# Optimization experiments

Hardware: AMD Instinct MI355X
Metric: run time of the kernel (lower is better)

## Reference

```python
import math
import jax, jax.numpy as jnp
from jax import lax
import numpy as np

D_MODEL = 1024
BATCH = 8
SEQ = 4096
DEPTH = 2

DN_HEADS = 8
DN_HEAD_DIM = 128
DN_WIDTH = DN_HEADS * DN_HEAD_DIM
DN_CONV = 4
DN_CHUNK = 64
DA_HEADS = 12
DA_HEAD_DIM = 64
DA_WIDTH = DA_HEADS * DA_HEAD_DIM
DA_PATTERNS = ((128, 1), (512, 4), (2048, 16))
DA_BLOCK = 128
ALIBI_MAX_EXP = 8.0
D_FF = 2816
MACARON_WEIGHT = 0.5
NORM_EPS = 1e-6
N_ADA = 9
IN_SPLITS = (3 * DN_WIDTH, DN_WIDTH, DN_HEADS, DN_HEADS,
             DA_WIDTH, DA_WIDTH, DA_WIDTH, D_MODEL, D_MODEL)
IN_COLS = 3 * DN_WIDTH + DN_WIDTH + 2 * DN_HEADS + 3 * DA_WIDTH + 2 * D_MODEL


def rmsnorm(x, g):
    xf = x.astype(jnp.float32)
    y = xf * lax.rsqrt(jnp.mean(xf * xf, axis=-1, keepdims=True) + NORM_EPS)
    return (y * g.astype(jnp.float32)).astype(x.dtype)


def l2norm(x):
    xf = x.astype(jnp.float32)
    return xf * lax.rsqrt(jnp.sum(xf * xf, axis=-1, keepdims=True) + NORM_EPS)


def modulate(x, shift, scale):
    return x * (1.0 + scale[:, None, :]) + shift[:, None, :]


def swiglu(x, w_gate, w_up, w_down):
    return (jax.nn.silu(x @ w_gate) * (x @ w_up)) @ w_down


def causal_depthwise_conv(x, w):
    K = w.shape[0]
    S = x.shape[1]
    xp = jnp.pad(x, ((0, 0), (K - 1, 0), (0, 0)))
    y = xp[:, 0:S] * w[0]
    for j in range(1, K):
        y = y + xp[:, j:j + S] * w[j]
    return y


def gated_delta_rule(q, k, v, g, beta):
    B, S, H, dk = q.shape
    dv = v.shape[-1]
    C = DN_CHUNK
    N = S // C
    f32 = jnp.float32

    def chunks(t):
        t = t.astype(f32).reshape((B, N, C, H) + t.shape[3:])
        return t.transpose((1, 0, 3, 2) + tuple(range(4, t.ndim)))

    qc, kc, vc = chunks(q), chunks(k), chunks(v)
    gc = jnp.cumsum(chunks(g), axis=-1)
    bc = chunks(beta)
    kb = kc * bc[..., None]
    vb = vc * bc[..., None]
    incl = jnp.tril(jnp.ones((C, C), dtype=bool))
    strict = jnp.tril(jnp.ones((C, C), dtype=bool), -1)
    decay = jnp.exp(jnp.where(incl, gc[..., :, None] - gc[..., None, :], -jnp.inf))
    m = jnp.where(strict, jnp.einsum('nbhid,nbhjd->nbhij', kb, kc) * decay, 0.0)
    a = m + jnp.eye(C, dtype=f32)
    u_c = lax.linalg.triangular_solve(a, vb, left_side=True, lower=True, unit_diagonal=True)
    w_c = lax.linalg.triangular_solve(a, kb * jnp.exp(gc)[..., None], left_side=True,
                                      lower=True, unit_diagonal=True)
    qk = jnp.einsum('nbhid,nbhjd->nbhij', qc, kc) * decay

    def step(state, xs):
        q_i, k_i, u_i, w_i, g_i, qk_i = xs
        v_new = u_i - jnp.einsum('bhcd,bhde->bhce', w_i, state)
        o_i = (jnp.einsum('bhcd,bhde->bhce', q_i * jnp.exp(g_i)[..., None], state)
               + jnp.einsum('bhij,bhje->bhie', qk_i, v_new))
        g_last = g_i[..., -1]
        state = (state * jnp.exp(g_last)[..., None, None]
                 + jnp.einsum('bhcd,bhce->bhde',
                              k_i * jnp.exp(g_last[..., None] - g_i)[..., None], v_new))
        return state, o_i

    state0 = jnp.zeros((B, H, dk, dv), f32)
    _, o = lax.scan(step, state0, (qc, kc, u_c, w_c, gc, qk))
    return o.transpose(1, 0, 3, 2, 4).reshape(B, S, H, dv)


def dilated_window_branch(q, k, v, slopes, window, dilation):
    B, S, H, dh = q.shape
    r = dilation
    n = S // r
    span = window // r
    nb = -(-n // DA_BLOCK)
    n_pad = nb * DA_BLOCK
    z = B * r

    def to_sub(t):
        t = t.reshape(B, n, r, H, dh).transpose(0, 2, 1, 3, 4).reshape(z, n, H, dh)
        return jnp.pad(t, ((0, 0), (0, n_pad - n), (0, 0), (0, 0)))

    def band(t):
        tp = jnp.pad(t, ((0, 0), (DA_BLOCK, 0), (0, 0), (0, 0)))
        prev = tp[:, :n_pad].reshape(z, nb, DA_BLOCK, H, dh)
        cur = t.reshape(z, nb, DA_BLOCK, H, dh)
        return jnp.concatenate([prev, cur], axis=2)

    qs, ks, vs = to_sub(q), to_sub(k), to_sub(v)
    qb = qs.reshape(z, nb, DA_BLOCK, H, dh)
    kb, vb = band(ks), band(vs)
    s = jnp.einsum('znqhd,znkhd->znhqk', qb, kb).astype(jnp.float32) * (dh ** -0.5)
    qi = jnp.arange(DA_BLOCK)[:, None]
    ki = jnp.arange(2 * DA_BLOCK)[None, :]
    dist = qi + DA_BLOCK - ki
    key_pos = jnp.arange(nb)[:, None, None] * DA_BLOCK + ki[None] - DA_BLOCK
    valid = (dist[None] >= 0) & (dist[None] <= span) & (key_pos >= 0)
    bias = -slopes[:, None, None] * (dist * r).astype(jnp.float32)[None]
    s = jnp.where(valid[None, :, None], s + bias[None, None], -jnp.inf)
    mx = jnp.max(s, axis=-1, keepdims=True)
    p = jnp.exp(s - mx)
    l = jnp.sum(p, axis=-1, keepdims=True)
    o = jnp.einsum('znhqk,znkhd->znqhd', (p / l).astype(v.dtype), vb).astype(jnp.float32)
    lse = (mx + jnp.log(l))[..., 0]
    o = o.reshape(z, n_pad, H, dh)[:, :n].reshape(B, r, n, H, dh)
    o = o.transpose(0, 2, 1, 3, 4).reshape(B, S, H, dh)
    lse = lse.transpose(0, 1, 3, 2).reshape(z, n_pad, H)[:, :n].reshape(B, r, n, H)
    lse = lse.transpose(0, 2, 1, 3).reshape(B, S, H)
    return o, lse


def hybrid_mixer(u, w_in, conv_w, a_log, dt_bias, dn_norm, w_a, w_b, w_o):
    B, S, _ = u.shape
    proj = u @ w_in
    idx = np.cumsum(IN_SPLITS)[:-1].tolist()
    dn_qkv, dn_z, dn_b, dn_a, da_q, da_k, da_v, gate_a, gate_b = jnp.split(proj, idx, axis=-1)

    qkv = jax.nn.silu(causal_depthwise_conv(dn_qkv, conv_w))
    q, k, v = jnp.split(qkv, 3, axis=-1)
    q = l2norm(q.reshape(B, S, DN_HEADS, DN_HEAD_DIM)) * (DN_HEAD_DIM ** -0.5)
    k = l2norm(k.reshape(B, S, DN_HEADS, DN_HEAD_DIM))
    v = v.reshape(B, S, DN_HEADS, DN_HEAD_DIM)
    beta = jax.nn.sigmoid(dn_b.astype(jnp.float32))
    g = -jnp.exp(a_log.astype(jnp.float32)) * jax.nn.softplus(
        dn_a.astype(jnp.float32) + dt_bias.astype(jnp.float32))
    o_a = gated_delta_rule(q, k, v, g, beta).astype(u.dtype)
    o_a = rmsnorm(o_a, dn_norm) * jax.nn.silu(dn_z.reshape(B, S, DN_HEADS, DN_HEAD_DIM))
    y_a = o_a.reshape(B, S, DN_WIDTH) @ w_a

    qd = da_q.reshape(B, S, DA_HEADS, DA_HEAD_DIM)
    kd = da_k.reshape(B, S, DA_HEADS, DA_HEAD_DIM)
    vd = da_v.reshape(B, S, DA_HEADS, DA_HEAD_DIM)
    slopes = 2.0 ** (-ALIBI_MAX_EXP * jnp.arange(1, DA_HEADS + 1, dtype=jnp.float32) / DA_HEADS)
    outs, lses = [], []
    for window, dilation in DA_PATTERNS:
        o_p, lse_p = dilated_window_branch(qd, kd, vd, slopes, window, dilation)
        outs.append(o_p)
        lses.append(lse_p)
    wts = jax.nn.softmax(jnp.stack(lses, axis=0), axis=0)
    o_b = jnp.sum(wts[..., None] * jnp.stack(outs, axis=0), axis=0).astype(u.dtype)
    y_b = o_b.reshape(B, S, DA_WIDTH) @ w_b

    merged = jax.nn.sigmoid(gate_a) * y_a + jax.nn.sigmoid(gate_b) * y_b
    return merged @ w_o


def setup_inputs(seed: int = 0) -> dict:
    key = jax.random.key(seed)
    ks = jax.random.split(key, 24)
    f32 = jnp.float32
    D = D_MODEL

    def nrm(k, shape, scale):
        return jax.random.normal(k, shape, f32) * scale

    x = nrm(ks[0], (BATCH, SEQ, D), 1.0)
    c = nrm(ks[1], (BATCH, D), 1.0)
    ada_w = nrm(ks[2], (DEPTH, D, N_ADA * D), 0.5 * D ** -0.5)
    ada_b = nrm(ks[3], (DEPTH, N_ADA * D), 0.02)
    ln_ffn1 = 1.0 + nrm(ks[4], (DEPTH, D), 0.02)
    ln_mix = 1.0 + nrm(ks[5], (DEPTH, D), 0.02)
    ln_ffn2 = 1.0 + nrm(ks[6], (DEPTH, D), 0.02)
    ffn1_wg = nrm(ks[7], (DEPTH, D, D_FF), D ** -0.5)
    ffn1_wu = nrm(ks[8], (DEPTH, D, D_FF), D ** -0.5)
    ffn1_wd = nrm(ks[9], (DEPTH, D_FF, D), D_FF ** -0.5)
    w_in = nrm(ks[10], (DEPTH, D, IN_COLS), D ** -0.5)
    conv_w = nrm(ks[11], (DEPTH, DN_CONV, 3 * DN_WIDTH), DN_CONV ** -0.5)
    a_log = jnp.log(jax.random.uniform(ks[12], (DEPTH, DN_HEADS), f32, 1.0, 16.0))
    dt = jnp.exp(jax.random.uniform(ks[13], (DEPTH, DN_HEADS), f32,
                                    math.log(1e-3), math.log(1e-1)))
    dt_bias = dt + jnp.log(-jnp.expm1(-dt))
    dn_norm = 1.0 + nrm(ks[14], (DEPTH, DN_HEAD_DIM), 0.02)
    w_a = nrm(ks[15], (DEPTH, DN_WIDTH, D), DN_WIDTH ** -0.5)
    w_b = nrm(ks[16], (DEPTH, DA_WIDTH, D), DA_WIDTH ** -0.5)
    w_o = nrm(ks[17], (DEPTH, D, D), D ** -0.5)
    ffn2_wg = nrm(ks[18], (DEPTH, D, D_FF), D ** -0.5)
    ffn2_wu = nrm(ks[19], (DEPTH, D, D_FF), D ** -0.5)
    ffn2_wd = nrm(ks[20], (DEPTH, D_FF, D), D_FF ** -0.5)
    final_norm = 1.0 + nrm(ks[21], (D,), 0.02)
    return {"x": x, "c": c, "ada_w": ada_w, "ada_b": ada_b,
            "ln_ffn1": ln_ffn1, "ln_mix": ln_mix, "ln_ffn2": ln_ffn2,
            "ffn1_wg": ffn1_wg, "ffn1_wu": ffn1_wu, "ffn1_wd": ffn1_wd,
            "w_in": w_in, "conv_w": conv_w, "a_log": a_log, "dt_bias": dt_bias,
            "dn_norm": dn_norm, "w_a": w_a, "w_b": w_b, "w_o": w_o,
            "ffn2_wg": ffn2_wg, "ffn2_wu": ffn2_wu, "ffn2_wd": ffn2_wd,
            "final_norm": final_norm}


def reference(x, c, ada_w, ada_b, ln_ffn1, ln_mix, ln_ffn2, ffn1_wg, ffn1_wu, ffn1_wd,
              w_in, conv_w, a_log, dt_bias, dn_norm, w_a, w_b, w_o,
              ffn2_wg, ffn2_wu, ffn2_wd, final_norm):
    h = x
    c_act = jax.nn.silu(c)
    for l in range(DEPTH):
        mod = c_act @ ada_w[l] + ada_b[l]
        (sh1, sc1, gt1, sh2, sc2, gt2, sh3, sc3, gt3) = jnp.split(mod, N_ADA, axis=-1)
        f = swiglu(modulate(rmsnorm(h, ln_ffn1[l]), sh1, sc1), ffn1_wg[l], ffn1_wu[l], ffn1_wd[l])
        h = h + MACARON_WEIGHT * gt1[:, None, :] * f
        u = modulate(rmsnorm(h, ln_mix[l]), sh2, sc2)
        m = hybrid_mixer(u, w_in[l], conv_w[l], a_log[l], dt_bias[l], dn_norm[l],
                         w_a[l], w_b[l], w_o[l])
        h = h + gt2[:, None, :] * m
        f = swiglu(modulate(rmsnorm(h, ln_ffn2[l]), sh3, sc3), ffn2_wg[l], ffn2_wu[l], ffn2_wd[l])
        h = h + MACARON_WEIGHT * gt3[:, None, :] * f
    return rmsnorm(h, final_norm)
```

## Files before the change

kernel.hip:

```cpp
#include <hip/hip_runtime.h>
#include <hip/hip_cooperative_groups.h>
#include <cstdio>
namespace cg = cooperative_groups;

typedef _Float16 h16;
typedef _Float16 h16x2 __attribute__((ext_vector_type(2)));
typedef _Float16 h16x4 __attribute__((ext_vector_type(4)));
typedef _Float16 h16x8 __attribute__((ext_vector_type(8)));
typedef float f32x4 __attribute__((ext_vector_type(4)));
#define LAS __attribute__((address_space(3)))
#define GAS __attribute__((address_space(1)))
template <class T> __device__ __forceinline__ T gld(const T* p) { return *(const GAS T*)p; }
template <class T> __device__ __forceinline__ void gst(T* p, T v) { *(GAS T*)p = v; }

constexpr int M_TOK = 32768, DM = 1024, FF = 2816, SEQ = 4096;
constexpr size_t MiB = 1024ull * 1024ull;
constexpr size_t R0 = 0;
constexpr size_t R1 = 256 * MiB;
constexpr size_t R2 = 320 * MiB;
constexpr size_t R3 = 368 * MiB;
constexpr size_t R4 = 496 * MiB;
constexpr size_t R3_T = R3, R3_QK = R3 + 32 * MiB, R3_HALO = R3 + 64 * MiB, R3_WDN = R3 + 74 * MiB, R3_WDA = R3 + 83 * MiB;
constexpr size_t R3_W1 = R3, R3_W2 = R3 + 12 * MiB;
constexpr size_t KiB = 1024ull;
// ... 459 lines not shown
    if (row0 < M_TOK) FIN_LOAD(vc, row0);
    for (; row0 < M_TOK; row0 += stride) {
        if (row0 + stride < M_TOK) FIN_LOAD(vn, row0 + stride);
#pragma unroll
        for (int u = 0; u < 2; ++u) {
            const int row = row0 + u * half;
            if (row < M_TOK) {
                float x[16]; float ss = 0.f;
#pragma unroll
                for (int e = 0; e < 8; ++e) { x[e] = (float)vc[u][0][e]; x[8 + e] = (float)vc[u][1][e]; }
#pragma unroll
                for (int e = 0; e < 16; ++e) ss += x[e] * x[e];
                ss = wave_sum(ss, lane);
                const float rstd = rsqrtf(ss * (1.0f / 1024.0f) + 1e-6f);
#pragma unroll
                for (int i = 0; i < 4; ++i) {
                    f32x4 o;
#pragma unroll
                    for (int j = 0; j < 4; ++j) o[j] = x[4 * i + j] * rstd * gv[i][j];
                    gst((f32x4*)(outp + (unsigned)row * DM + 16 * lane + 4 * i), o);
                }
            }
        }
#pragma unroll
        for (int u = 0; u < 2; ++u) { vc[u][0] = vn[u][0]; vc[u][1] = vn[u][1]; }
    }
#undef FIN_LOAD
}

__device__ __forceinline__ void phase_attn(const h16* Pda, h16* ob, float* lse, int pat, unsigned char* ldsb) {
    int tid = threadIdx.x; LAUNDER_V(tid); int bid = blockIdx.x; LAUNDER_S(bid);
    const int lane = tid & 63, w = __builtin_amdgcn_readfirstlane(tid >> 6), fr = lane & 15, g = lane >> 4;
    const int r = (pat == 0) ? 1 : (pat == 1 ? 4 : 16);
    const int nbk2 = 16 / r;
    h16* Ks = (h16*)ldsb;
    h16* Vs = Ks + 384 * 72;
    h16* Qs = Vs + 384 * 72;
    h16x8 pk[6], pv[6], pq[4];
#define ATT_MAP(v_) ((((v_) & 7) * 192) + ((v_) >> 3))
#define ATT_LOAD(vitem_) do { const int item_ = ATT_MAP(vitem_); const int b_ = (item_) / 192, rem_ = (item_) % 192, h_ = rem_ / 16, rest_ = rem_ % 16, p_ = rest_ / nbk2, nbA_ = 2 * (rest_ % nbk2); \
        int tl_ = tid; LAUNDER_V(tl_); const h16* base_ = Pda + (unsigned)b_ * SEQ * 2304 + h_ * 64; \
        _Pragma("unroll") for (int it = 0; it < 6; ++it) { const int c = tl_ + 512 * it, j = c >> 3, part = c & 7, s = 128 * (nbA_ - 1) + j; \
            pk[it] = (h16x8){0, 0, 0, 0, 0, 0, 0, 0}; pv[it] = pk[it]; \
            if (s >= 0) { const h16* rowp = base_ + (unsigned)(p_ + r * s) * 2304 + part * 8; pk[it] = gld((const h16x8*)(rowp + 768)); pv[it] = gld((const h16x8*)(rowp + 1536)); } } \
        _Pragma("unroll") for (int it = 0; it < 4; ++it) { const int c = tl_ + 512 * it, i = c >> 3, part = c & 7, s = 128 * nbA_ + i; \
            pq[it] = gld((const h16x8*)(base_ + (unsigned)(p_ + r * s) * 2304 + part * 8)); } } while (0)
    const int G_ = (int)gridDim.x;
    if (bid < 1536) ATT_LOAD(bid);
    for (int item = bid; item < 1536; item += G_) {
        {
        {
        const int mitem = ATT_MAP(item);
        const int b = mitem / 192, rem = mitem % 192, h = rem / 16, rest = rem % 16;
        const int p = rest / nbk2, nbA = 2 * (rest % nbk2);
#pragma unroll
        for (int it = 0; it < 6; ++it) {
            const int c = tid + 512 * it, j = c >> 3, part = c & 7;
            *(h16x8*)(Ks + j * 72 + part * 8) = pk[it];
            *(h16x8*)(Vs + j * 72 + part * 8) = pv[it];
        }
#pragma unroll
        for (int it = 0; it < 4; ++it) {
            const int c = tid + 512 * it, i = c >> 3, part = c & 7;
            *(h16x8*)(Qs + i * 72 + part * 8) = pq[it] * (h16)0.18033688f;
        }
        LDS_BARRIER();
        if (item + G_ < 1536) ATT_LOAD(item + G_);
#pragma unroll
        for (int qb = 0; qb < 2; ++qb) {
        const int nb = nbA + qb;
        const h16* Kb = Ks + 128 * qb * 72; const h16* Vb = Vs + 128 * qb * 72; const h16* Qb = Qs + 128 * qb * 72;
        float lp_pre = 0.f; h16x4 prev_pre[4];
#pragma unroll
        for (int dt = 0; dt < 4; ++dt) prev_pre[dt] = (h16x4){0, 0, 0, 0};
        if (pat > 0) {
            const unsigned tok_ = (unsigned)b * SEQ + p + r * (128 * nb + 16 * w + fr);
            lp_pre = gld(lse + tok_ * 12 + h);
#pragma unroll
            for (int dt = 0; dt < 4; ++dt) prev_pre[dt] = gld((const h16x4*)(ob + tok_ * 768 + h * 64 + 4 * g + 16 * dt));
        }
        const float slope = __builtin_amdgcn_exp2f(-8.0f * (float)(h + 1) / 12.0f);
        const float sr = slope * (float)r * 1.4426950408889634f;
        h16x8 qf[2];
#pragma unroll
        for (int kk = 0; kk < 2; ++kk) qf[kk] = *(const h16x8*)(Qb + (16 * w + fr) * 72 + 32 * kk + 8 * g);
        float sc[9][4];
        float mx = -1e30f;
        const int iq = 16 * w + fr;
        float brg[4];
#pragma unroll
        for (int rg = 0; rg < 4; ++rg) brg[rg] = -sr * (float)(fr + 128 - 4 * g - rg);
#pragma unroll
        for (int tt = 0; tt < 9; ++tt) {
            const int jt = w + tt;
            const bool tile_ok = (jt <= 15) && (nb > 0 || jt >= 8);
            if (tile_ok) {
                f32x4 acc = {0.f, 0.f, 0.f, 0.f};
#pragma unroll
                for (int kk = 0; kk < 2; ++kk) { const h16x8 kf = *(const h16x8*)(Kb + (16 * jt + fr) * 72 + 32 * kk + 8 * g); acc = MFMA16(kf, qf[kk], acc); }
                const float bt = sr * (float)(16 * tt);
#pragma unroll
                for (int rg = 0; rg < 4; ++rg) {
                    float sv = acc[rg] + (brg[rg] + bt);
                    if (tt == 0) sv = (4 * g + rg >= fr) ? sv : -1e30f;
                    if (tt == 8) sv = (4 * g + rg <= fr) ? sv : -1e30f;
                    sc[tt][rg] = sv; mx = fmaxf(mx, sv);
                }
            } else {
#pragma unroll
                for (int rg = 0; rg < 4; ++rg) sc[tt][rg] = -1e30f;
            }
        }
        mx = fmaxf(mx, shx(mx, 16, lane)); mx = fmaxf(mx, shx(mx, 32, lane));
        float lsum = 0.f;
#pragma unroll
        for (int tt = 0; tt < 9; ++tt)
#pragma unroll
            for (int rg = 0; rg < 4; ++rg) { const float pv = __builtin_amdgcn_exp2f(sc[tt][rg] - mx); sc[tt][rg] = pv; lsum += pv; }
        lsum += shx(lsum, 16, lane); lsum += shx(lsum, 32, lane);
        f32x4 o[4];
#pragma unroll
        for (int dt = 0; dt < 4; ++dt) o[dt] = (f32x4){0.f, 0.f, 0.f, 0.f};
#pragma unroll
        for (int kk2 = 0; kk2 < 5; ++kk2) {
            const int ta = 2 * kk2, tb = 2 * kk2 + 1;
            h16x8 pf;
#pragma unroll
            for (int rg = 0; rg < 4; ++rg) { pf[rg] = (h16)sc[ta][rg]; pf[4 + rg] = (tb <= 8) ? (h16)sc[tb < 9 ? tb : 8][rg] : (h16)0.f; }
            const int ja = (w + ta) < 15 ? (w + ta) : 15, jb = (w + tb) < 15 ? (w + tb) : 15;
#pragma unroll
            for (int dt = 0; dt < 4; ++dt) {
                const h16x4 va = tr_read4(Vb + (16 * ja + 4 * g + (fr >> 2)) * 72 + 16 * dt + 4 * (fr & 3));
                const h16x4 vb = tr_read4(Vb + (16 * jb + 4 * g + (fr >> 2)) * 72 + 16 * dt + 4 * (fr & 3));
                o[dt] = MFMA16(cat8(va, vb), pf, o[dt]);
            }
        }
        {
            const int t = p + r * (128 * nb + iq);
            const unsigned tok = (unsigned)b * SEQ + t;
            const float inv = 1.0f / lsum, lse_p = (mx + __builtin_amdgcn_logf(lsum)) * 0.6931471805599453f;
            float w1 = 0.f, w2 = inv, lse_new = lse_p;
            if (pat > 0) {
                const float lp = lp_pre, m2 = fmaxf(lp, lse_p), e1 = fexp(lp - m2), e2 = fexp(lse_p - m2), den = e1 + e2;
                w1 = e1 / den; w2 = e2 * inv / den; lse_new = m2 + flog(den);
            }
            h16* op = ob + tok * 768 + h * 64 + 4 * g;
#pragma unroll
            for (int dt = 0; dt < 4; ++dt) {
                h16x4 prev = {0, 0, 0, 0};
                if (pat > 0) prev = prev_pre[dt];
                h16x4 res;
#pragma unroll
                for (int rg = 0; rg < 4; ++rg) res[rg] = (h16)(w1 * (float)prev[rg] + w2 * o[dt][rg]);
                gst((h16x4*)(op + 16 * dt), res);
            }
            if (pat < 2 && g == 0) gst(lse + tok * 12 + h, lse_new);
        }
        }
        LDS_BARRIER();
        }
    }
    }
#undef ATT_LOAD
#undef ATT_MAP
}

__device__ __forceinline__ void phase_halo(const h16* Pdn, h16* halo) {
    const int total = 8 * 64 * 3 * 384;
    int tid = threadIdx.x; LAUNDER_V(tid); int bid = blockIdx.x; LAUNDER_S(bid);
    for (int c = bid * 512 + tid; c < total; c += gridDim.x * 512) {
        const int part = c % 384, e = (c / 384) % 3, bn = c / (384 * 3), n = bn & 63, b = bn >> 6;
        if (n == 0) continue;
        *(h16x8*)(halo + ((unsigned)bn * 3 + e) * 3072 + part * 8) = *(const h16x8*)(Pdn + ((unsigned)b * SEQ + 64 * n - 3 + e) * 4096 + part * 8);
    }
}

__device__ __forceinline__ void phase_dnprep(h16* Pdn, const h16* halo, const float* bd, const float* convw, const float* a_log, const float* dt_bias,
                             h16* Tg, h16* qkg, float* gcg, float* betag, LAS unsigned char* ldsl, unsigned char* ldsb) {
    int bid = blockIdx.x; LAUNDER_S(bid);
    const int w = __builtin_amdgcn_readfirstlane((int)threadIdx.x >> 6);
    constexpr int RP = 384;
    constexpr int RAWB = 67 * RP * 2;
    h16* qn = (h16*)(ldsb + 2 * RAWB);
    h16* kn = qn + 64 * 136;
    float* Mm = (float*)(kn + 64 * 136);
    float* cw = Mm + 64 * 68;
    float* gcs = cw + 4 * 384;
    float* bts = gcs + 64;
    float cv[4] = {0.f, 0.f, 0.f, 0.f}, pbr = 0.f, par_ = 0.f;
#define PREP_FETCH(item_, buf_) do { const int b_ = (item_) >> 9, h_ = ((item_) >> 6) & 7, n_ = (item_) & 63; int t_ = threadIdx.x; LAUNDER_V(t_); const int ln_ = t_ & 63; const unsigned tok0_ = (unsigned)b_ * SEQ + 64 * n_; \
        _Pragma("unroll") for (int it = 0; it < 7; ++it) { const int blk = w + 8 * it; if (blk < 51) { const int L = blk * 1024 + ln_ * 16, row = L / 768, q = (L - row * 768) >> 4; \
            const int coff_ = (q >> 4) * 1024 + h_ * 128 + (q & 15) * 8; \
            const h16* src = (row >= 3) ? Pdn + (tok0_ + row - 3) * 4096 + coff_ : halo + ((unsigned)(b_ * 64 + n_) * 3 + row) * 3072 + coff_; \
            if (L < RAWB && (row >= 3 || n_ > 0)) __builtin_amdgcn_global_load_lds((const unsigned*)src, (LAS unsigned*)(ldsl + (buf_) * RAWB + blk * 1024), 16, 0, 0); } } \
        _Pragma("unroll") for (int j = 0; j < 4; ++j) { if (t_ < 384) cv[j] = gld(convw + j * 3072 + (t_ >> 7) * 1024 + h_ * 128 + (t_ & 127)); } \
        if (w == 0) { pbr = gld(bd + (tok0_ + ln_) * 16 + h_); par_ = gld(bd + (tok0_ + ln_) * 16 + 8 + h_); } } while (0)
    if (bid < 4096) PREP_FETCH(bid, 0);
    int cur = 0;
    for (int item = bid; item < 4096; item += gridDim.x, cur ^= 1) {
        const int b = item >> 9, h = (item >> 6) & 7, n = item & 63;
        int tl = threadIdx.x; LAUNDER_V(tl);
        const int lane = tl & 63, fr = lane & 15, g = lane >> 4;
        const unsigned tok0 = (unsigned)b * SEQ + 64 * n;
        const unsigned bh0 = (unsigned)(b * 8 + h) * SEQ + 64 * n;
        h16* raw = (h16*)(ldsb + cur * RAWB);
        float* X = (float*)raw;
        float* Zs = X + 64 * 68;
        asm volatile("s_waitcnt vmcnt(0)" ::: "memory");
        if (n == 0 && tl < 144) { int z0 = 0; LAUNDER_V(z0); const float zf = __int_as_float(z0); *(f32x4*)(raw + tl * 8) = (f32x4){zf, zf, zf, zf}; }
#pragma unroll
        for (int j = 0; j < 4; ++j) if (tl < 384) cw[j * 384 + tl] = cv[j];
        if (w == 0) {
            const float br = pbr, ar = par_;
            const float beta = 1.0f / (1.0f + fexp(-br));
            const float xs = ar + dt_bias[h];
            const float sp = (xs > 20.f) ? xs : flog(1.0f + fexp(xs));
            float gg = -fexp(a_log[h]) * sp;
#pragma unroll
            for (int o = 1; o < 64; o <<= 1) { const float t = __int_as_float(__builtin_amdgcn_ds_bpermute(((lane >= o) ? (lane - o) : lane) << 2, __float_as_int(gg))); if (lane >= o) gg += t; }
            gcs[lane] = gg; bts[lane] = beta; gst(gcg + bh0 + lane, gg); gst(betag + bh0 + lane, beta);
        }
        LDS_BARRIER();
        if (item + (int)gridDim.x < 4096) PREP_FETCH(item + (int)gridDim.x, cur ^ 1);
        {
            const int rr = lane >> 3, cp = lane & 7, i = 8 * w + rr;
            h16* gp = Pdn + (tok0 + i) * 4096 + h * 128 + 16 * cp;
            const float bt_i = bts[i];
#pragma unroll
            for (int seg = 0; seg < 3; ++seg) {
                float y[16];
#pragma unroll
                for (int e = 0; e < 16; ++e) y[e] = 0.f;
#pragma unroll
                for (int j = 0; j < 4; ++j) {
                    const h16x8 x0 = *(const h16x8*)(raw + (i + j) * RP + seg * 128 + 16 * cp), x1 = *(const h16x8*)(raw + (i + j) * RP + seg * 128 + 16 * cp + 8);
                    const f32x4* cwp = (const f32x4*)(cw + j * 384 + seg * 128 + 16 * cp);
                    const f32x4 c0 = cwp[0], c1 = cwp[1], c2 = cwp[2], c3 = cwp[3];
#pragma unroll
                    for (int e = 0; e < 4; ++e) {
                        y[e] += c0[e] * (float)x0[e]; y[4 + e] += c1[e] * (float)x0[4 + e];
                        y[8 + e] += c2[e] * (float)x1[e]; y[12 + e] += c3[e] * (float)x1[4 + e];
                    }
                }
#pragma unroll
                for (int e = 0; e < 16; ++e) y[e] = silu_f(y[e]);
                float scl = bt_i;
                if (seg < 2) {
                    float ss = 0.f;
#pragma unroll
                    for (int e = 0; e < 16; ++e) ss += y[e] * y[e];
                    ss += shx(ss, 1, lane); ss += shx(ss, 2, lane); ss += shx(ss, 4, lane);
                    scl = rsqrtf(ss + 1e-6f) * (seg == 0 ? 0.08838834764831845f : 1.0f);
                }
                h16x8 o0, o1;
#pragma unroll
                for (int e = 0; e < 8; ++e) { o0[e] = (h16)(y[e] * scl); o1[e] = (h16)(y[8 + e] * scl); }
                if (seg == 0) { *(h16x8*)(qn + i * 136 + 16 * cp) = o0; *(h16x8*)(qn + i * 136 + 16 * cp + 8) = o1; }
                if (seg == 1) { *(h16x8*)(kn + i * 136 + 16 * cp) = o0; *(h16x8*)(kn + i * 136 + 16 * cp + 8) = o1; }
                gst((h16x8*)(gp + seg * 1024), o0); gst((h16x8*)(gp + seg * 1024 + 8), o1);
            }
        }
        LDS_BARRIER();
#pragma unroll
        for (int idx0 = 0; idx0 < 4; ++idx0) {
            const int idx = w + 8 * idx0;
            const int isqk = idx >> 4, ti = (idx >> 2) & 3, tj = idx & 3;
            f32x4 acc = {0.f, 0.f, 0.f, 0.f};
            if (tj <= ti) {
                const h16* As = isqk ? qn : kn;
#pragma unroll
                for (int kk = 0; kk < 4; ++kk) {
                    const h16x8 a = *(const h16x8*)(As + (16 * ti + fr) * 136 + 32 * kk + 8 * g);
                    const h16x8 bb = *(const h16x8*)(kn + (16 * tj + fr) * 136 + 32 * kk + 8 * g);
                    acc = MFMA16(a, bb, acc);
                }
            }
#pragma unroll
            for (int rg = 0; rg < 4; ++rg) {
                const int i = 16 * ti + 4 * g + rg, j = 16 * tj + fr;
                const float dec = fexp(fminf(gcs[i] - gcs[j], 0.f));
                if (!isqk) Mm[i * 68 + j] = (j < i) ? acc[rg] * bts[i] * dec : 0.f;
                else gst(qkg + (bh0 + i) * 64 + j, (h16)((j <= i) ? acc[rg] * dec : 0.f));
            }
        }
        for (int e = tl; e < 4096; e += 512) { const int r = e >> 6, c = e & 63; if ((c >> 4) > (r >> 4)) X[r * 68 + c] = 0.f; }
        LDS_BARRIER();
        if (w < 4 && lane < 16) {
            const int q = w, c = lane;
            float x[16];
#pragma unroll
            for (int i = 0; i < 16; ++i) {
                float mrow[16];
#pragma unroll
                for (int q4 = 0; q4 < 4; ++q4) { const f32x4 t4 = *(const f32x4*)(Mm + (16 * q + i) * 68 + 16 * q + 4 * q4); mrow[4 * q4] = t4[0]; mrow[4 * q4 + 1] = t4[1]; mrow[4 * q4 + 2] = t4[2]; mrow[4 * q4 + 3] = t4[3]; }
                float sacc = (i == c) ? 1.f : 0.f;
#pragma unroll
                for (int j = 0; j < 16; ++j) if (j < i) sacc -= mrow[j] * x[j];
                x[i] = sacc;
            }
#pragma unroll
            for (int i = 0; i < 16; ++i) X[(16 * q + i) * 68 + 16 * q + c] = x[i];
        }
        LDS_BARRIER();
#pragma unroll 1
        for (int ib = 1; ib < 4; ++ib) {
            const int ncol = 16 * ib;
            for (int e = tl; e < 16 * ncol; e += 512) {
                const int r = e & 15, c = e >> 4;
                float sacc = 0.f;
#pragma unroll 1
                for (int kb = 0; kb < ib; ++kb) {
                    float mv[16], xv[16];
#pragma unroll
                    for (int q4 = 0; q4 < 4; ++q4) { const f32x4 t4 = *(const f32x4*)(Mm + (ncol + r) * 68 + 16 * kb + 4 * q4); mv[4 * q4] = t4[0]; mv[4 * q4 + 1] = t4[1]; mv[4 * q4 + 2] = t4[2]; mv[4 * q4 + 3] = t4[3]; }
#pragma unroll
                    for (int kk = 0; kk < 16; ++kk) xv[kk] = X[(16 * kb + kk) * 68 + c];
#pragma unroll
                    for (int kk = 0; kk < 16; ++kk) sacc += mv[kk] * xv[kk];
                }
                Zs[r * 52 + c] = sacc;
            }
            LDS_BARRIER();
            for (int e = tl; e < 16 * ncol; e += 512) {
                const int r = e & 15, c = e >> 4;
                float tv[16], zv[16];
#pragma unroll
                for (int q4 = 0; q4 < 4; ++q4) { const f32x4 t4 = *(const f32x4*)(X + (ncol + r) * 68 + ncol + 4 * q4); tv[4 * q4] = t4[0]; tv[4 * q4 + 1] = t4[1]; tv[4 * q4 + 2] = t4[2]; tv[4 * q4 + 3] = t4[3]; }
#pragma unroll
                for (int m = 0; m < 16; ++m) zv[m] = Zs[m * 52 + c];
                float sacc = 0.f;
#pragma unroll
                for (int m = 0; m < 16; ++m) sacc += tv[m] * zv[m];
                X[(ncol + r) * 68 + c] = -sacc;
            }
            LDS_BARRIER();
        }
        {
            const int i = tl >> 3, part = tl & 7;
            h16x8 o;
#pragma unroll
            for (int e = 0; e < 8; ++e) o[e] = (h16)X[i * 68 + 8 * part + e];
            gst((h16x8*)(Tg + (bh0 + i) * 64 + 8 * part), o);
        }
        LDS_BARRIER();
    }
#undef PREP_FETCH
}

__device__ __forceinline__ void phase_scan(h16* Pdn, const h16* Tg, const h16* qkg, const float* gcg, const float* betag, unsigned char* ldsb) {
    int tid = threadIdx.x; LAUNDER_V(tid); int bid = blockIdx.x; LAUNDER_S(bid);
    const int lane = tid & 63, w = __builtin_amdgcn_readfirstlane(tid >> 6), fr = lane & 15, g = lane >> 4;
    constexpr int OQ = 0, OK_ = 64 * 136, OT = 2 * 64 * 136, OQK = OT + 64 * 72, OV = OQK + 64 * 72, OSC = OV + 64 * 64, BUFH = OSC + 256;
    if (bid < 128) {
        const int item = bid;
        const int bh = (item & 7) * 8 + (item >> 4), s = (item >> 3) & 1, b = bh >> 3, h = bh & 7;
        f32x4 S[8];
#pragma unroll
        for (int tk = 0; tk < 8; ++tk) S[tk] = (f32x4){0.f, 0.f, 0.f, 0.f};
#define SCAN_LD(n_, R_) do { const unsigned tok0_ = (unsigned)b * SEQ + 64 * (n_), bh0_ = (unsigned)bh * SEQ + 64 * (n_); int lt = tid - 256; LAUNDER_V(lt); \
            _Pragma("unroll") for (int it = 0; it < 4; ++it) { const int c = lt + 256 * it, i = c >> 4, part = c & 15; const h16* rp = Pdn + (tok0_ + i) * 4096 + h * 128 + part * 8; \
                R_[it] = gld((const h16x8*)rp); R_[4 + it] = gld((const h16x8*)(rp + 1024)); } \
            _Pragma("unroll") for (int it = 0; it < 2; ++it) { const int c = lt + 256 * it, i = c >> 3, part = c & 7; \
                R_[8 + it] = gld((const h16x8*)(Tg + (bh0_ + i) * 64 + part * 8)); R_[10 + it] = gld((const h16x8*)(qkg + (bh0_ + i) * 64 + part * 8)); \
                R_[12 + it] = gld((const h16x8*)(Pdn + (tok0_ + i) * 4096 + 2048 + h * 128 + 64 * s + part * 8)); } \
            if (lt < 32) R_[14] = gld((const h16x8*)(((lt < 16) ? gcg : betag) + bh0_ + 4 * (lt & 15))); } while (0)
#define SCAN_ST(buf_, R_) do { h16* B_ = (h16*)ldsb + (buf_) * BUFH; int lt = tid - 256; LAUNDER_V(lt); \
            _Pragma("unroll") for (int it = 0; it < 4; ++it) { const int c = lt + 256 * it, i = c >> 4, part = c & 15; \
                *(h16x8*)(B_ + OQ + i * 136 + part * 8) = R_[it]; *(h16x8*)(B_ + OK_ + i * 136 + part * 8) = R_[4 + it]; } \
            _Pragma("unroll") for (int it = 0; it < 2; ++it) { const int c = lt + 256 * it, i = c >> 3, part = c & 7; \
                *(h16x8*)(B_ + OT + i * 72 + part * 8) = R_[8 + it]; *(h16x8*)(B_ + OQK + i * 72 + part * 8) = R_[10 + it]; *(h16x8*)(B_ + OV + i * 64 + part * 8) = R_[12 + it]; } \
            if (lt < 32) *(h16x8*)(B_ + OSC + 8 * lt) = R_[14]; } while (0)
        if (w >= 4) {
            h16x8 R0[15], R1[15], R2[15];
            SCAN_LD(0, R0); SCAN_ST(0, R0);
            SCAN_LD(1, R1); SCAN_LD(2, R2); SCAN_LD(3, R0);
            LDS_BARRIER();
#pragma unroll 1
            for (int n = 0; n < 63; n += 3) {
                SCAN_ST((n + 1) & 1, R1); if (n + 4 < 64) SCAN_LD(n + 4, R1);
                LDS_BARRIER();
                SCAN_ST((n + 2) & 1, R2); if (n + 5 < 64) SCAN_LD(n + 5, R2);
                LDS_BARRIER();
                SCAN_ST((n + 3) & 1, R0); if (n + 6 < 64) SCAN_LD(n + 6, R0);
                LDS_BARRIER();
            }
            LDS_BARRIER();
        } else {
        int tc = tid; LAUNDER_V(tc);
        __builtin_amdgcn_s_setprio(3);
        const int lane = tc & 63, fr = lane & 15, g = lane >> 4; (void)lane;
        LDS_BARRIER();
#pragma unroll 1
        for (int n = 0; n < 64; ++n) {
            const unsigned tok0 = (unsigned)b * SEQ + 64 * n;
            const h16* B = (const h16*)ldsb + (n & 1) * BUFH;
            const h16* qn = B + OQ; const h16* kn = B + OK_; const h16* Tm = B + OT; const h16* qkm = B + OQK; const h16* vbs = B + OV;
            const float* gcs = (const float*)(B + OSC); const float* bts = gcs + 64;
            {
                GAS h16* ob = (GAS h16*)(Pdn + (tok0 * 4096 + 2048 + h * 128 + 64 * s));
                const float g_last = gcs[63], e_last = fexp(g_last);
                h16x8 Sf[4];
#pragma unroll
                for (int kk = 0; kk < 4; ++kk)
#pragma unroll
                    for (int rg = 0; rg < 4; ++rg) { Sf[kk][rg] = (h16)S[2 * kk][rg]; Sf[kk][4 + rg] = (h16)S[2 * kk + 1][rg]; }
#define LD_A(F, ti_) do { _Pragma("unroll") for (int kk = 0; kk < 4; ++kk) { const h16* kp = kn + (16 * (ti_) + fr) * 136 + 32 * kk + 4 * g; const h16* qp = qn + (16 * (ti_) + fr) * 136 + 32 * kk + 4 * g; \
                    F[2 * kk] = cat8(*(const h16x4*)kp, *(const h16x4*)(kp + 16)); F[2 * kk + 1] = cat8(*(const h16x4*)qp, *(const h16x4*)(qp + 16)); } } while (0)
#define LD_T(F, base_) do { _Pragma("unroll") for (int ti = 0; ti < 4; ++ti) _Pragma("unroll") for (int k2 = 0; k2 < 2; ++k2) { const h16* tp = (base_) + (16 * ti + fr) * 72 + 32 * k2 + 4 * g; \
                    F[2 * ti + k2] = cat8(*(const h16x4*)tp, *(const h16x4*)(tp + 16)); } } while (0)
#define LD_K(F, tk0_) do { _Pragma("unroll") for (int t = 0; t < 4; ++t) _Pragma("unroll") for (int k2 = 0; k2 < 2; ++k2) { const h16* kp = kn + (32 * k2 + 4 * g + (fr >> 2)) * 136 + 16 * ((tk0_) + t) + 4 * (fr & 3); \
                    F[2 * t + k2] = cat8(tr_read4(kp), tr_read4(kp + 16 * 136)); } } while (0)
#define CP_F(D, S_) do { _Pragma("unroll") for (int q = 0; q < 8; ++q) D[q] = S_[q]; } while (0)
#define LD_S(G_, B_, V_, ti_) do { G_ = *(const f32x4*)(gcs + 16 * (ti_) + 4 * g); B_ = *(const f32x4*)(bts + 16 * (ti_) + 4 * g); V_ = tr_read4(vbs + (16 * (ti_) + 4 * g + (fr >> 2)) * 64 + 16 * w + 4 * (fr & 3)); } while (0)
                h16x8 F0[8], F1[8];
                f32x4 gc0, bt0, gc1 = {0.f, 0.f, 0.f, 0.f}, bt1 = {0.f, 0.f, 0.f, 0.f}; h16x4 vb0, vb1 = {0, 0, 0, 0};
                LD_A(F0, 0); LD_S(gc0, bt0, vb0, 0);
                f32x4 R[4], O[4];
#pragma unroll
                for (int ti = 0; ti < 4; ++ti) {
                    if (ti < 3) { LD_A(F1, ti + 1); LD_S(gc1, bt1, vb1, ti + 1); } else LD_T(F1, Tm);
                    __builtin_amdgcn_sched_barrier(0);
                    f32x4 ka = {0.f, 0.f, 0.f, 0.f}, qa = {0.f, 0.f, 0.f, 0.f};
#pragma unroll
                    for (int kk = 0; kk < 4; ++kk) { ka = MFMA16(F0[2 * kk], Sf[kk], ka); qa = MFMA16(F0[2 * kk + 1], Sf[kk], qa); }
#pragma unroll
                    for (int rg = 0; rg < 4; ++rg) { const float eg = fexp(gc0[rg]); R[ti][rg] = (float)vb0[rg] - bt0[rg] * eg * ka[rg]; O[ti][rg] = eg * qa[rg]; }
                    CP_F(F0, F1); gc0 = gc1; bt0 = bt1; vb0 = vb1;
                }
                h16x8 Rf[2];
#pragma unroll
                for (int k2 = 0; k2 < 2; ++k2)
#pragma unroll
                    for (int rg = 0; rg < 4; ++rg) { Rf[k2][rg] = (h16)R[2 * k2][rg]; Rf[k2][4 + rg] = (h16)R[2 * k2 + 1][rg]; }
                LD_T(F1, qkm);
                __builtin_amdgcn_sched_barrier(0);
                f32x4 Vn[4];
#pragma unroll
                for (int ti = 0; ti < 4; ++ti) {
                    f32x4 acc = {0.f, 0.f, 0.f, 0.f};
#pragma unroll
                    for (int k2 = 0; k2 < 2; ++k2) acc = MFMA16(F0[2 * ti + k2], Rf[k2], acc);
                    Vn[ti] = acc;
                }
                CP_F(F0, F1);
                h16x8 Vf[2], V2f[2];
#pragma unroll
                for (int k2 = 0; k2 < 2; ++k2) {
                    const f32x4 gca = *(const f32x4*)(gcs + 32 * k2 + 4 * g), gcb = *(const f32x4*)(gcs + 32 * k2 + 16 + 4 * g);
#pragma unroll
                    for (int rg = 0; rg < 4; ++rg) {
                        Vf[k2][rg] = (h16)Vn[2 * k2][rg]; Vf[k2][4 + rg] = (h16)Vn[2 * k2 + 1][rg];
                        V2f[k2][rg] = (h16)(Vn[2 * k2][rg] * fexp(g_last - gca[rg])); V2f[k2][4 + rg] = (h16)(Vn[2 * k2 + 1][rg] * fexp(g_last - gcb[rg]));
                    }
                }
                LD_K(F1, 0);
                __builtin_amdgcn_sched_barrier(0);
#pragma unroll
                for (int ti = 0; ti < 4; ++ti) {
#pragma unroll
                    for (int k2 = 0; k2 < 2; ++k2) O[ti] = MFMA16(F0[2 * ti + k2], Vf[k2], O[ti]);
#pragma unroll
                    for (int rg = 0; rg < 4; ++rg) {
                        const int i = 16 * ti + 4 * g + rg;
                        ob[i * 4096 + 16 * w + fr] = (h16)O[ti][rg];
                    }
                }
                CP_F(F0, F1);
                LD_K(F1, 4);
                __builtin_amdgcn_sched_barrier(0);
#pragma unroll
                for (int t = 0; t < 4; ++t) {
                    f32x4 acc = S[t] * e_last;
#pragma unroll
                    for (int k2 = 0; k2 < 2; ++k2) acc = MFMA16(F0[2 * t + k2], V2f[k2], acc);
                    S[t] = acc;
                }
                __builtin_amdgcn_sched_barrier(0);
#pragma unroll
                for (int t = 0; t < 4; ++t) {
                    f32x4 acc = S[4 + t] * e_last;
#pragma unroll
                    for (int k2 = 0; k2 < 2; ++k2) acc = MFMA16(F1[2 * t + k2], V2f[k2], acc);
                    S[4 + t] = acc;
                }
#undef LD_A
#undef LD_S
#undef LD_T
#undef LD_K
#undef CP_F
            }
            LDS_BARRIER();
        }
        __builtin_amdgcn_s_setprio(0);
        }
#undef SCAN_LD
#undef SCAN_ST
    }
}

__device__ __forceinline__ void phase_gnorm(h16* Pdn, const float* dn_norm) {
    int tid = threadIdx.x; LAUNDER_V(tid); int bid = blockIdx.x; LAUNDER_S(bid);
    const int lane = tid & 63, w = __builtin_amdgcn_readfirstlane(tid >> 6);
    const int hh = lane >> 3, cp = lane & 7;
    const int stride = gridDim.x * 16, half = gridDim.x * 8;
    float gn[16];
#pragma unroll
    for (int q4 = 0; q4 < 4; ++q4) { const f32x4 t4 = *(const f32x4*)(dn_norm + 16 * cp + 4 * q4); gn[4 * q4] = t4[0]; gn[4 * q4 + 1] = t4[1]; gn[4 * q4 + 2] = t4[2]; gn[4 * q4 + 3] = t4[3]; }
    h16x8 oc[2][2], zc[2][2], on[2][2], zn[2][2];
#define GN_LOAD(O_, Z_, r0_) do { _Pragma("unroll") for (int u = 0; u < 2; ++u) { const int row = (r0_) + u * half; if (row < M_TOK) { const h16* rp = Pdn + (unsigned)row * 4096 + 2048 + hh * 128 + 16 * cp; \
        O_[u][0] = gld((const h16x8*)rp); O_[u][1] = gld((const h16x8*)(rp + 8)); Z_[u][0] = gld((const h16x8*)(rp + 1024)); Z_[u][1] = gld((const h16x8*)(rp + 1032)); } } } while (0)
    int row0 = bid * 8 + w;
    if (row0 < M_TOK) GN_LOAD(oc, zc, row0);
    for (; row0 < M_TOK; row0 += stride) {
        if (row0 + stride < M_TOK) GN_LOAD(on, zn, row0 + stride);
#pragma unroll
        for (int u = 0; u < 2; ++u) {
            const int row = row0 + u * half;
            if (row < M_TOK) {
                float ss = 0.f;
#pragma unroll
                for (int e = 0; e < 8; ++e) { const float a0 = (float)oc[u][0][e], a1 = (float)oc[u][1][e]; ss += a0 * a0 + a1 * a1; }
                ss += shx(ss, 1, lane); ss += shx(ss, 2, lane); ss += shx(ss, 4, lane);
                const float rstd = rsqrtf(ss * (1.0f / 128.0f) + 1e-6f);
                h16x8 r0, r1;
#pragma unroll
                for (int e = 0; e < 8; ++e) {
                    r0[e] = (h16)((float)oc[u][0][e] * rstd * gn[e] * silu_f((float)zc[u][0][e]));
                    r1[e] = (h16)((float)oc[u][1][e] * rstd * gn[8 + e] * silu_f((float)zc[u][1][e]));
                }
                h16* wp = Pdn + (unsigned)row * 4096 + 2048 + hh * 128 + 16 * cp;
                gst((h16x8*)wp, r0); gst((h16x8*)(wp + 8), r1);
            }
        }
#pragma unroll
        for (int u = 0; u < 2; ++u) { oc[u][0] = on[u][0]; oc[u][1] = on[u][1]; zc[u][0] = zn[u][0]; zc[u][1] = zn[u][1]; }
    }
#undef GN_LOAD
}

#define XB_TMO      128
#define XB_XCNT(j)  (256  + 64 * (j))
#define XB_XSUB(j)  (1280 + 64 * (j))
#define XB_XGEN(j)  (2304 + 64 * (j))
#define XB_TOP      3328
#define XB_TOPGEN   3392
#define XCD_BAR_WORDS 3456
#define XB_SPIN_CAP (1u << 18)
__device__ __forceinline__ unsigned xb_ld(unsigned* p)              { return __hip_atomic_load(p, __ATOMIC_RELAXED, __HIP_MEMORY_SCOPE_AGENT); }
__device__ __forceinline__ unsigned xb_add(unsigned* p, unsigned v) { return __hip_atomic_fetch_add(p, v, __ATOMIC_RELAXED, __HIP_MEMORY_SCOPE_AGENT); }
__device__ __forceinline__ unsigned xb_xcc_id() { return (unsigned)__builtin_amdgcn_s_getreg((3 << 11) | 20) & 0xFu; }
#define XB_SPIN(cond, bar) do { unsigned _sp = 0; while (cond) { __builtin_amdgcn_s_sleep(1); \
    if ((++_sp & 255u) == 0u) { if (xb_ld(&(bar)[XB_TMO])) break; if (_sp > XB_SPIN_CAP) { atomicAdd(&(bar)[XB_TMO], 1u); break; } } } } while (0)
__device__ __forceinline__ void xcd_barrier_complete(unsigned* bar, unsigned x, unsigned& nloc, unsigned& nx) {
    const unsigned G = gridDim.x * gridDim.y * gridDim.z;
    unsigned sum, cnt, mine, sp = 0u;
    for (;;) {
        sum = 0u; cnt = 0u; mine = 0u;
#pragma unroll
        for (unsigned j = 0; j < 16; ++j) { const unsigned c = xb_ld(&bar[XB_XCNT(j)]); sum += c; cnt += (c > 0u) ? 1u : 0u; mine = (j == x) ? c : mine; }
        if (sum == G) break;
        __builtin_amdgcn_s_sleep(1);
        if ((++sp & 255u) == 0u) { if (xb_ld(&bar[XB_TMO])) break; if (sp > XB_SPIN_CAP) { atomicAdd(&bar[XB_TMO], 1u); break; } }
    }
    nloc = mine > 0u ? mine : 1u; nx = cnt > 0u ? cnt : 1u;
}
__device__ __forceinline__ void xcd_barrier(unsigned* bar, unsigned x, volatile LAS unsigned* st) {
    asm volatile("s_waitcnt vmcnt(0)" ::: "memory");
    __syncthreads();
    if (threadIdx.x == 0) {
        __builtin_amdgcn_s_waitcnt(0);
        unsigned nloc = st[0], nx = st[1];
        if (nloc == 0u) { xcd_barrier_complete(bar, x, nloc, nx); st[0] = nloc; st[1] = nx; }
        const unsigned old = xb_add(&bar[XB_XSUB(x)], 1u);
        const unsigned gen = old / nloc;
        if (old + 1u == (gen + 1u) * nloc) {
            __builtin_amdgcn_fence(__ATOMIC_RELEASE, "agent");
            asm volatile("s_waitcnt vmcnt(0)" ::: "memory");
            const unsigned og = xb_add(&bar[XB_TOP], 1u);
            const unsigned tg = og / nx;
            if (og + 1u == (tg + 1u) * nx) xb_add(&bar[XB_TOPGEN], 1u);
            else XB_SPIN(xb_ld(&bar[XB_TOPGEN]) == tg, bar);
            __builtin_amdgcn_fence(__ATOMIC_ACQUIRE, "agent");
            xb_add(&bar[XB_XGEN(x)], 1u);
            asm volatile("s_waitcnt vmcnt(0)" ::: "memory");
        } else {
            XB_SPIN(xb_ld(&bar[XB_XGEN(x)]) == gen, bar);
            __builtin_amdgcn_fence(__ATOMIC_ACQUIRE, "agent");
            asm volatile("s_waitcnt vmcnt(0)" ::: "memory");
        }
    }
    __syncthreads();
}

#ifndef PROBE_GEMM2
constexpr int NPROG = 15;
__constant__ unsigned char PROG[NPROG] = {0, 1, 2, 4, 5, 6, 7, 8, 10, 11, 13, 14, 15, 17, 18};
#else
constexpr int NPROG = 24;
__constant__ unsigned char PROG[NPROG] = {0, 1, 1, 2, 3, 4, 4, 5, 6, 7, 8, 8, 9, 10, 11, 12, 13, 13, 14, 15, 16, 17, 17, 18};
#endif
__global__ void __launch_bounds__(512, 2) fwd_mega(Params p) {
    extern __shared__ __attribute__((aligned(16))) unsigned char lds[];
    cg::grid_group grid = cg::this_grid();
    LAS unsigned char* ldsl = (LAS unsigned char*)lds;
    volatile LAS unsigned* bst = (volatile LAS unsigned*)(ldsl + 161792);
    if (threadIdx.x == 0) { bst[0] = 0u; bst[1] = 0u; (void)xb_add((unsigned*)(p.ws + R4_BAR) + XB_XCNT(xb_xcc_id()), 1u); }
    __syncthreads();
    { unsigned char* ws0 = p.ws; LAUNDER_S(ws0); phase_mod(p.in[1], p.in[2], p.in[3], (float*)(ws0 + R4_MOD), lds); }
    if (p.ws == nullptr) grid.sync();
    xcd_barrier((unsigned*)(p.ws + R4_BAR), xb_xcc_id(), bst);
#pragma unroll 1
    for (int pc = 0; pc < NPROG * 2; ++pc) {
        const int l = (pc >= NPROG) ? 1 : 0;
        const int sl = PROG[pc - NPROG * l];
        const int step = 19 * l + sl;
        if (l == 1 && sl == 0) continue;
        unsigned char* ws = p.ws; LAUNDER_S(ws);
            const int G = gridDim.x; int bid = blockIdx.x; LAUNDER_S(bid);
        const float* x = p.in[0];
        h16* hbuf = (h16*)p.out;
        h16* XN = (h16*)(ws + R1);
        h16* HID = (h16*)(ws + R0);
        h16* Pda = (h16*)(ws + R0);
        h16* Pdn = (h16*)(ws + R0);
        h16* OB = (h16*)(ws + R2);
        h16* GATES = (h16*)(ws + R3);
        h16* Tg = (h16*)(ws + R3_T); h16* QKg = (h16*)(ws + R3_QK); h16* HALO = (h16*)(ws + R3_HALO);
        h16* Wdn = (h16*)(ws + R3_WDN); h16* Wda = (h16*)(ws + R3_WDA);
        const size_t ffoff = (l == 1 && (sl == 1 || sl == 2)) ? 32 * MiB : 0;
        h16* W1t = (h16*)(ws + R3_W1 + ffoff); h16* W2t = (h16*)(ws + R3_W2 + ffoff);
        h16* Wg = (h16*)(ws + R4_WG); h16* Wa = (h16*)(ws + R4_WA); h16* Wb = (h16*)(ws + R4_WB); h16* Wo = (h16*)(ws + R4_WO);
        float* MOD = (float*)(ws + R4_MOD); float* BD = (float*)(ws + R4_BD); float* LSE = (float*)(ws + R4_LSE);
        float* GC = (float*)(ws + R4_GC); float* BETA = (float*)(ws + R4_BETA);


        const float* modl = MOD + (unsigned)l * 8 * 9216;
        const bool first = (step == 0) || (step == 2);
        const float* hin32 = first ? x : (const float*)nullptr;
        if (sl == 0) {
            if (step == 0) phase_norm(hin32, hbuf, p.in[4], modl, 0, 1, XN);
        } else if (sl == 1 || sl == 17) {
            pg8::Gemm gm{XN, W1t, M_TOK, 2 * FF, 1024, 1024}; pg8::StaticOrder S; S.init(M_TOK, 2 * FF, G, bid);
            pg8::EpiSwiglu E{HID}; pg8::gemm_phase(ldsl, gm, S, E);
        } else if (sl == 2 || sl == 18 || sl == 15) {
            const bool wo = (sl == 15);
            pg8::Gemm gm{wo ? XN : HID, wo ? Wo : W2t, M_TOK, 1024, wo ? 1024 : FF, wo ? 1024 : FF}; pg8::StaticOrder S; S.init(M_TOK, 1024, G, bid);
            const bool lastffn = (l == 1 && sl == 18);
            h16* HB2 = (h16*)(ws + R3 + 32 * MiB);
            if (!lastffn) {
                const int nl = (sl == 18) ? 1 : l;
                const float* modn = MOD + (unsigned)nl * 8 * 9216;
                const int nsh = (sl == 2) ? 3 : (sl == 15 ? 6 : 0);
                const float* lnn = ((sl == 2) ? p.in[5] : (sl == 15 ? p.in[6] : p.in[4])) + nl * 1024;
                const unsigned use = (l == 0) ? (sl == 2 ? 1u : (sl == 15 ? 2u : 3u)) : (sl == 2 ? 4u : 5u);
                if (first) {
                    pg8::EpiResidNorm<true> E{x, hbuf, hbuf, modl + 2 * 1024, 0.5f, XN, lnn, modn + nsh * 1024, modn + (nsh + 1) * 1024,
                                              (float*)(ws + R2), (unsigned*)(p.ws + R4_BAR + 16384), 4u * use, (float*)nullptr, ldsl + 131072};
                    pg8::gemm_phase(ldsl, gm, S, E);
                } else {
                    pg8::EpiResidNorm<false> E{nullptr, hbuf, (wo && l == 1) ? HB2 : hbuf, modl + (wo ? 5 : (sl == 2 ? 2 : 8)) * 1024, wo ? 1.0f : 0.5f, XN, lnn, modn + nsh * 1024, modn + (nsh + 1) * 1024,
                                               (float*)(ws + R2), (unsigned*)(p.ws + R4_BAR + 16384), 4u * use, (float*)nullptr, ldsl + 131072};
                    pg8::gemm_phase(ldsl, gm, S, E);
                }
            } else {
                pg8::EpiResidNorm<false, true> E{nullptr, HB2, HB2, modl + 8 * 1024, 0.5f, XN, p.in[21], p.in[21], p.in[21],
                                                 (float*)(ws + R2), (unsigned*)(p.ws + R4_BAR + 16384), 4u * 6u, p.out, ldsl + 131072};
                pg8::gemm_phase(ldsl, gm, S, E);
            }
        } else if (sl == 4 || sl == 8 || sl == 13) {
            if (sl == 13) phase_gnorm(Pdn, p.in[14] + l * 128);
            const int N = (sl == 4) ? 2560 : (sl == 8 ? 4096 : 2048);
            pg8::Gemm gm{XN, sl == 4 ? Wda : (sl == 8 ? Wdn : Wg), M_TOK, N, 1024, 1024}; pg8::StaticOrder S; S.init(M_TOK, N, G, bid);
            pg8::EpiStore E{sl == 4 ? Pda : (sl == 8 ? Pdn : GATES), sl == 4 ? 2304 : (sl == 8 ? 4096 : 2048), BD, sl == 4 ? 9 : (sl == 8 ? 16 : 8), sl == 13 ? 1 : 0, sl == 8 ? HALO : (h16*)nullptr};
            pg8::gemm_phase(ldsl, gm, S, E);
        } else if (sl >= 5 && sl <= 7) {
            phase_attn(Pda, OB, LSE, sl - 5, lds);
        } else if (sl == 10) {
            phase_dnprep(Pdn, HALO, BD, p.in[11] + (unsigned)l * 4 * 3072, p.in[12] + l * 8, p.in[13] + l * 8, Tg, QKg, GC, BETA, ldsl, lds);
        } else if (sl == 11) {
            phase_scan(Pdn, Tg, QKg, GC, BETA, lds);
        } else if (sl == 14) {
#pragma unroll 1
            for (int q = 0; q < 2; ++q) {
                pg8::Gemm gm{q ? OB : Pdn + 2048, q ? Wb : Wa, M_TOK, 1024, q ? 768 : 1024, q ? 768 : 4096}; pg8::StaticOrder S; S.init(M_TOK, 1024, G, bid);
                pg8::EpiMerge E{XN, GATES, q ? 1024 : 0, q}; pg8::gemm_phase(ldsl, gm, S, E);
                __syncthreads();
            }
        }
        {
            const int ck = (sl == 0) ? 0 : (sl == 2 ? 3 : (sl == 15 ? 16 : ((sl == 18 && l == 0) ? 0 : -1)));
            const int cl = (sl == 18) ? 1 : l;
            h16* cW1 = (h16*)(ws + R3_W1 + ((sl == 18) ? 32 * MiB : 0)); h16* cW2 = (h16*)(ws + R3_W2 + ((sl == 18) ? 32 * MiB : 0));
            if (ck >= 0) {
            const int nconv = (ck == 3) ? 7 : 3;
    #pragma unroll 1
                for (int ci = 0; ci < nconv; ++ci) {
                    const float* src; int ldsrc, coloff = 0, nvalid, Ntot, K = 1024, inter = -1; h16* dst;
                    if (ck == 3) {
                        const float* win = p.in[10] + (unsigned)l * 1024 * 8464;
                        if (ci == 0)      { src = win; ldsrc = 8464; coloff = 4112; nvalid = 2304; Ntot = 2304; dst = Wda; }
                        else if (ci == 1) { src = win; ldsrc = 8464; coloff = 0;    nvalid = 4096; Ntot = 4096; dst = Wdn; }
                        else if (ci == 6) { src = win; ldsrc = 8464; coloff = 4096; nvalid = 16;   Ntot = 256;  dst = Wda + 2304 * 1024; }
                        else if (ci == 2) { src = win; ldsrc = 8464; coloff = 6416; nvalid = 2048; Ntot = 2048; dst = Wg; }
                        else if (ci == 3) { src = p.in[15] + (unsigned)l * 1024 * 1024; ldsrc = 1024; nvalid = 1024; Ntot = 1024; dst = Wa; }
                        else if (ci == 4) { src = p.in[16] + (unsigned)l * 768 * 1024;  ldsrc = 1024; nvalid = 1024; Ntot = 1024; K = 768; dst = Wb; }
                        else              { src = p.in[17] + (unsigned)l * 1024 * 1024; ldsrc = 1024; nvalid = 1024; Ntot = 1024; dst = Wo; }
                    } else {
                        const bool f2 = (ck == 16);
                        if (ci == 0)      { src = (f2 ? p.in[18] : p.in[7]) + (unsigned)cl * 1024 * FF; ldsrc = FF; nvalid = FF; Ntot = FF; dst = cW1; inter = 0; }
                        else if (ci == 1) { src = (f2 ? p.in[19] : p.in[8]) + (unsigned)cl * 1024 * FF; ldsrc = FF; nvalid = FF; Ntot = FF; dst = cW1; inter = 1; }
                        else              { src = (f2 ? p.in[20] : p.in[9]) + (unsigned)cl * FF * 1024; ldsrc = 1024; nvalid = 1024; Ntot = 1024; K = FF; dst = cW2; }
                    }
                    conv_w(src, ldsrc, coloff, nvalid, Ntot, K, dst, inter, lds);
                }

            }
        }
        xcd_barrier((unsigned*)(p.ws + R4_BAR), xb_xcc_id(), bst);
    }
}

extern "C" void kernel_launch(void* const* d_in, const int* in_sizes, int n_in, void* d_out, int out_size, void* d_ws, size_t ws_size, hipStream_t stream) {
    static int grid = 0;
    if (grid == 0) {
        if (n_in != 22 || ws_size < WS_NEED) { fprintf(stderr, "kernel_launch: unexpected n_in %d or ws_size %zu (< %zu)\n", n_in, ws_size, (size_t)WS_NEED); grid = -1; return; }
        int dev = 0, cus = 0, per_cu = 0;
        hipGetDevice(&dev);
        hipDeviceGetAttribute(&cus, hipDeviceAttributeMultiprocessorCount, dev);
        hipFuncSetAttribute((const void*)fwd_mega, hipFuncAttributeMaxDynamicSharedMemorySize, LDS_BYTES);
        hipOccupancyMaxActiveBlocksPerMultiprocessor(&per_cu, (const void*)fwd_mega, 512, LDS_BYTES);
        if (per_cu < 1) per_cu = 1;
        if (per_cu > 1) per_cu = 1;
        grid = cus * per_cu;
        (void)hipGetLastError();
    }
    if (grid < 0) return;
    Params p{};
    for (int i = 0; i < 22; ++i) p.in[i] = (const float*)d_in[i];
    p.out = (float*)d_out; p.ws = (unsigned char*)d_ws;
    (void)hipMemsetAsync((unsigned char*)d_ws + R4_BAR, 0, 32768, stream);
    void* args[] = {&p};
    hipError_t e = hipLaunchCooperativeKernel((const void*)fwd_mega, dim3(grid), dim3(512), args, LDS_BYTES, stream);
    if (e != hipSuccess) fprintf(stderr, "cooperative launch failed: %s (grid %d)\n", hipGetErrorString(e), grid);
}
```

Before: 5.480 ms.

## Restructure blocked triangular inverse into recursive doubling and drop scan priority boost

The off-diagonal assembly of the 64x64 unit-lower-triangular inverse used to run as three sequential column-block steps, each with two barriers and loop-carried work. It now runs as recursive doubling: both 16x16 off-diagonal blocks are formed in parallel, then the 32x32 lower block from the two 32-wide halves, giving four barriers in total with full-thread utilisation and padded LDS strides. The s_setprio(3) boost on the scan compute waves is also removed, which changes how they are scheduled against the loader waves. Both the T-matrix precompute phase and the scan phase are affected, and the new indexing must exactly reproduce the previous block inverse.

```diff
diff --git a/kernel.hip b/kernel.hip
--- a/kernel.hip
+++ b/kernel.hip
@@ -785,39 +785,45 @@
             for (int i = 0; i < 16; ++i) X[(16 * q + i) * 68 + 16 * q + c] = x[i];
         }
         LDS_BARRIER();
-#pragma unroll 1
-        for (int ib = 1; ib < 4; ++ib) {
-            const int ncol = 16 * ib;
-            for (int e = tl; e < 16 * ncol; e += 512) {
-                const int r = e & 15, c = e >> 4;
+        {
+            const int which = tl >> 8, r = (tl >> 4) & 15, c = tl & 15, rb = which ? 48 : 16, cb = which ? 32 : 0;
+            float sacc = 0.f;
+#pragma unroll
+            for (int k = 0; k < 16; ++k) sacc += Mm[(rb + r) * 68 + cb + k] * X[(cb + k) * 68 + cb + c];
+            Zs[(which * 16 + r) * 17 + c] = sacc;
+        }
+        LDS_BARRIER();
+        {
+            const int which = tl >> 8, r = (tl >> 4) & 15, c = tl & 15, rb = which ? 48 : 16, cb = which ? 32 : 0;
+            float sacc = 0.f;
+#pragma unroll
+            for (int m = 0; m < 16; ++m) sacc += X[(rb + r) * 68 + rb + m] * Zs[(which * 16 + m) * 17 + c];
+            X[(rb + r) * 68 + cb + c] = -sacc;
+        }
+        LDS_BARRIER();
+        {
+            float zv[2];
+#pragma unroll
+            for (int it = 0; it < 2; ++it) {
+                const int e = tl + 512 * it, r = e >> 5, c = e & 31;
                 float sacc = 0.f;
-#pragma unroll 1
-                for (int kb = 0; kb < ib; ++kb) {
-                    float mv[16], xv[16];
-#pragma unroll
-                    for (int q4 = 0; q4 < 4; ++q4) { const f32x4 t4 = *(const f32x4*)(Mm + (ncol + r) * 68 + 16 * kb + 4 * q4); mv[4 * q4] = t4[0]; mv[4 * q4 + 1] = t4[1]; mv[4 * q4 + 2] = t4[2]; mv[4 * q4 + 3] = t4[3]; }
-#pragma unroll
-                    for (int kk = 0; kk < 16; ++kk) xv[kk] = X[(16 * kb + kk) * 68 + c];
-#pragma unroll
-                    for (int kk = 0; kk < 16; ++kk) sacc += mv[kk] * xv[kk];
-                }
-                Zs[r * 52 + c] = sacc;
-            }
-            LDS_BARRIER();
-            for (int e = tl; e < 16 * ncol; e += 512) {
-                const int r = e & 15, c = e >> 4;
-                float tv[16], zv[16];
-#pragma unroll
-                for (int q4 = 0; q4 < 4; ++q4) { const f32x4 t4 = *(const f32x4*)(X + (ncol + r) * 68 + ncol + 4 * q4); tv[4 * q4] = t4[0]; tv[4 * q4 + 1] = t4[1]; tv[4 * q4 + 2] = t4[2]; tv[4 * q4 + 3] = t4[3]; }
-#pragma unroll
-                for (int m = 0; m < 16; ++m) zv[m] = Zs[m * 52 + c];
-                float sacc = 0.f;
-#pragma unroll
-                for (int m = 0; m < 16; ++m) sacc += tv[m] * zv[m];
-                X[(ncol + r) * 68 + c] = -sacc;
-            }
-            LDS_BARRIER();
-        }
+#pragma unroll
+                for (int k = 0; k < 32; ++k) sacc += Mm[(32 + r) * 68 + k] * X[k * 68 + c];
+                zv[it] = sacc;
+            }
+#pragma unroll
+            for (int it = 0; it < 2; ++it) { const int e = tl + 512 * it, r = e >> 5, c = e & 31; Zs[r * 33 + c] = zv[it]; }
+        }
+        LDS_BARRIER();
+#pragma unroll
+        for (int it = 0; it < 2; ++it) {
+            const int e = tl + 512 * it, r = e >> 5, c = e & 31;
+            float sacc = 0.f;
+#pragma unroll
+            for (int m = 0; m < 32; ++m) sacc += X[(32 + r) * 68 + 32 + m] * Zs[m * 33 + c];
+            X[(32 + r) * 68 + c] = -sacc;
+        }
+        LDS_BARRIER();
         {
             const int i = tl >> 3, part = tl & 7;
             h16x8 o;
@@ -870,7 +876,6 @@
             LDS_BARRIER();
         } else {
         int tc = tid; LAUNDER_V(tc);
-        __builtin_amdgcn_s_setprio(3);
         const int lane = tc & 63, fr = lane & 15, g = lane >> 4; (void)lane;
         LDS_BARRIER();
 #pragma unroll 1
@@ -974,7 +979,6 @@
             }
             LDS_BARRIER();
         }
-        __builtin_amdgcn_s_setprio(0);
         }
 #undef SCAN_LD
 #undef SCAN_ST
```

Result: no change. 5.422 ms (-1.1%).
